# Kernel tuning notes

Hardware: AMD Instinct MI355X
Metric: run time of the kernel (lower is better)

Reference implementation:

```python
import jax, jax.numpy as jnp
from jax import lax

D_MODEL = 1024
BATCH = 32
SEQ = 256
DEPTH = 4
DEC_BATCH = 4
DEC_SEQ = 4096
PAST_LEN = 256

GRID_W = 64
N_EVEN = (DEPTH + 1) // 2
N_ODD = DEPTH // 2
EPS = 1e-6
NEG_INF = -1e30
A_HEADS = 8
A_KV_HEADS = 2
GQA_GROUP = A_HEADS // A_KV_HEADS
HEAD_DIM = 64
WINDOW = 128
BLOCK = 128
ROPE_BASE = 10000.0
B_HEADS = 4
B_DK = 64
B_DV = 128
GATE_RANK = 16
GATE_NORMALIZER = 16.0
GLA_CHUNK = 16
D_RNN = D_MODEL
RG_BLOCKS = 16
RG_BW = D_RNN // RG_BLOCKS
RG_C = 8.0
CONV_W = 4
D_FF = 2816
FFN_CONV_W = 3
A_Q = A_HEADS * HEAD_DIM
A_KV = A_KV_HEADS * HEAD_DIM
B_QK = B_HEADS * B_DK
B_V = B_HEADS * B_DV
EVEN_IN = A_Q + 2 * A_KV + 2 * B_QK + 2 * B_V + 2 * GATE_RANK
MIX_OUT = A_Q + B_V


def _rmsnorm(x, g):
    xf = x.astype(jnp.float32)
    y = xf * lax.rsqrt(jnp.mean(xf * xf, axis=-1, keepdims=True) + EPS)
    return (y * g.astype(jnp.float32)).astype(x.dtype)


def _modulation(cond, w_ada, b_ada):
    m = jax.nn.silu(cond) @ w_ada + b_ada
    return jnp.split(m[:, None, :], 6, axis=-1)


def _modulate(x, g, shift, scale):
    return _rmsnorm(x, g) * (1.0 + scale) + shift


def _dwconv(x, w, b):
    width = w.shape[0]
    left = width // 2
    t_len = x.shape[1]
    xp = jnp.pad(x, ((0, 0), (left, width - 1 - left), (0, 0)))
    out = xp[:, 0:t_len] * w[0]
    for k in range(1, width):
        out = out + xp[:, k:k + t_len] * w[k]
    return out + b


def _axial_rope_tables(t_len, dtype):
    rows = t_len // GRID_W
    row = jnp.repeat(jnp.arange(rows, dtype=jnp.float32), GRID_W)
    col = jnp.tile(jnp.arange(GRID_W, dtype=jnp.float32), rows)
    n_freq = HEAD_DIM // 4
    inv_freq = jnp.power(ROPE_BASE, -jnp.arange(n_freq, dtype=jnp.float32) / n_freq)
    ang_r = row[:, None, None] * inv_freq
    ang_c = col[:, None, None] * inv_freq
    return (jnp.cos(ang_r).astype(dtype), jnp.sin(ang_r).astype(dtype),
            jnp.cos(ang_c).astype(dtype), jnp.sin(ang_c).astype(dtype))


def _rot_half(t, cos, sin):
    n = t.shape[-1] // 2
    t1, t2 = t[..., :n], t[..., n:]
    return jnp.concatenate([t1 * cos - t2 * sin, t1 * sin + t2 * cos], axis=-1)


def _axial_rope(x, cos_r, sin_r, cos_c, sin_c):
    half = HEAD_DIM // 2
    return jnp.concatenate([_rot_half(x[..., :half], cos_r, sin_r),
                            _rot_half(x[..., half:], cos_c, sin_c)], axis=-1)


def _attn_context(q, k, v, sink):
    bsz, s_len = q.shape[0], q.shape[1]
    nq = s_len // BLOCK
    qb = (q * HEAD_DIM ** -0.5).reshape(bsz, nq, BLOCK, A_KV_HEADS, GQA_GROUP, HEAD_DIM).transpose(1, 0, 2, 3, 4, 5)
    sink_l = sink.astype(jnp.float32).reshape(A_KV_HEADS, GQA_GROUP)[None, :, :, None, None]

    def one_block(qblk):
        s = jnp.einsum('bqkgd,bskd->bkgqs', qblk, k, preferred_element_type=jnp.float32)
        logits = jnp.concatenate([s, jnp.broadcast_to(sink_l, s.shape[:-1] + (1,))], axis=-1)
        p = jax.nn.softmax(logits, axis=-1)[..., :-1].astype(v.dtype)
        return jnp.einsum('bkgqs,bskd->bqkgd', p, v)

    o = lax.map(one_block, qb)
    return o.transpose(1, 0, 2, 3, 4, 5).reshape(bsz, s_len, A_Q)


def _attn_latent(q, k, v, k_ctx, v_ctx, sink):
    bsz, t_len = q.shape[0], q.shape[1]
    nb = t_len // BLOCK
    qb = (q * HEAD_DIM ** -0.5).reshape(bsz, nb, BLOCK, A_KV_HEADS, GQA_GROUP, HEAD_DIM).transpose(1, 0, 2, 3, 4, 5)

    def neighbours(t):
        tb = jnp.pad(t, ((0, 0), (BLOCK, BLOCK), (0, 0), (0, 0))).reshape(bsz, nb + 2, BLOCK, A_KV_HEADS, HEAD_DIM)
        win = jnp.concatenate([tb[:, :-2], tb[:, 1:-1], tb[:, 2:]], axis=2)
        return win.transpose(1, 0, 2, 3, 4)

    kw, vw = neighbours(k), neighbours(v)
    qi = jnp.arange(BLOCK)[:, None]
    kj = jnp.arange(3 * BLOCK)[None, :]
    rel = kj - BLOCK - qi
    kpos = (jnp.arange(nb)[:, None, None] - 1) * BLOCK + kj[None]
    valid = (jnp.abs(rel) <= WINDOW)[None] & (kpos >= 0) & (kpos < t_len)
    sink_l = sink.astype(jnp.float32).reshape(A_KV_HEADS, GQA_GROUP)[None, :, :, None, None]

    def one_block(args):
        qblk, kblk, vblk, ok = args
        s_w = jnp.einsum('bqkgd,bskd->bkgqs', qblk, kblk, preferred_element_type=jnp.float32)
        s_w = jnp.where(ok[None, None, None], s_w, NEG_INF)
        s_c = jnp.einsum('bqkgd,bpkd->bkgqp', qblk, k_ctx, preferred_element_type=jnp.float32)
        snk = jnp.broadcast_to(sink_l, s_w.shape[:-1] + (1,))
        p = jax.nn.softmax(jnp.concatenate([s_w, s_c, snk], axis=-1), axis=-1).astype(v.dtype)
        return (jnp.einsum('bkgqs,bskd->bqkgd', p[..., :3 * BLOCK], vblk)
                + jnp.einsum('bkgqp,bpkd->bqkgd', p[..., 3 * BLOCK:-1], v_ctx))

    o = lax.map(one_block, (qb, kw, vw, valid))
    return o.transpose(1, 0, 2, 3, 4, 5).reshape(bsz, t_len, A_Q)


def _gla_chunked(q, k, v, log_a, s0):
    bsz, t_len, nh, dk = q.shape
    dv = v.shape[-1]
    n = t_len // GLA_CHUNK

    def chunks(t):
        return t.reshape(bsz, n, GLA_CHUNK, nh, t.shape[-1]).transpose(1, 0, 3, 2, 4).astype(jnp.float32)

    qc, kc, vc, lc = chunks(q), chunks(k), chunks(v), chunks(log_a)
    b = jnp.cumsum(lc, axis=3)
    causal = jnp.tril(jnp.ones((GLA_CHUNK, GLA_CHUNK), dtype=bool))[:, :, None]
    rel = b[..., :, None, :] - b[..., None, :, :]
    decay = jnp.exp(jnp.where(causal, rel, NEG_INF))
    scores = jnp.einsum('nbhid,nbhijd,nbhjd->nbhij', qc, decay, kc)
    o_intra = jnp.einsum('nbhij,nbhjv->nbhiv', scores, vc)
    b_last = b[..., -1:, :]
    q_in = qc * jnp.exp(b)
    k_in = kc * jnp.exp(b_last - b)
    a_chunk = jnp.exp(b_last[..., 0, :])

    def step(s, xs):
        qi, ki, vi, ai = xs
        o = jnp.einsum('bhcd,bhdv->bhcv', qi, s)
        s = ai[..., None] * s + jnp.einsum('bhcd,bhcv->bhdv', ki, vi)
        return s, o

    s_fin, o_inter = lax.scan(step, s0.astype(jnp.float32), (q_in, k_in, vc, a_chunk))
    o = (o_intra + o_inter).transpose(1, 0, 3, 2, 4).reshape(bsz, t_len, nh, dv)
    return o.astype(v.dtype), s_fin.astype(v.dtype)


def _gla_bidir(q, k, v, la_f, la_b, s0_f, s0_b):
    o_f, s_f = _gla_chunked(q, k, v, la_f, s0_f)
    o_b, s_b = _gla_chunked(q[:, ::-1], k[:, ::-1], v[:, ::-1], la_b[:, ::-1], s0_b)
    return o_f + o_b[:, ::-1], s_f, s_b


def _even_project(h, w_in, w_gate_f, b_gate_f, w_gate_b, b_gate_b):
    bsz, t_len = h.shape[0], h.shape[1]
    sizes = (A_Q, A_KV, A_KV, B_QK, B_QK, B_V, B_V, GATE_RANK, GATE_RANK)
    cuts = [sum(sizes[:n]) for n in range(1, len(sizes))]
    q_a, k_a, v_a, q_b, k_b, v_b, g_b, r_f, r_b = jnp.split(h @ w_in, cuts, axis=-1)
    q_a = q_a.reshape(bsz, t_len, A_HEADS, HEAD_DIM)
    k_a = k_a.reshape(bsz, t_len, A_KV_HEADS, HEAD_DIM)
    v_a = v_a.reshape(bsz, t_len, A_KV_HEADS, HEAD_DIM)
    q_b = q_b.reshape(bsz, t_len, B_HEADS, B_DK) * (B_DK ** -0.5)
    k_b = k_b.reshape(bsz, t_len, B_HEADS, B_DK)
    v_b = v_b.reshape(bsz, t_len, B_HEADS, B_DV)
    la_f = jax.nn.log_sigmoid((r_f @ w_gate_f + b_gate_f).astype(jnp.float32)).reshape(bsz, t_len, B_HEADS, B_DK) / GATE_NORMALIZER
    la_b = jax.nn.log_sigmoid((r_b @ w_gate_b + b_gate_b).astype(jnp.float32)).reshape(bsz, t_len, B_HEADS, B_DK) / GATE_NORMALIZER
    return q_a, k_a, v_a, q_b, k_b, v_b, g_b, la_f, la_b


def _even_output(o_a, o_b, g_b, gla_norm, w_out):
    bsz, t_len = o_a.shape[0], o_a.shape[1]
    o_b = _rmsnorm(o_b, gla_norm).reshape(bsz, t_len, B_V) * jax.nn.silu(g_b)
    return jnp.concatenate([o_a, o_b], axis=-1) @ w_out


def _even_context(h, w_in, sink, w_gate_f, b_gate_f, w_gate_b, b_gate_b, gla_norm, w_out):
    q_a, k_a, v_a, q_b, k_b, v_b, g_b, la_f, la_b = _even_project(h, w_in, w_gate_f, b_gate_f, w_gate_b, b_gate_b)
    o_a = _attn_context(q_a, k_a, v_a, sink)
    s0 = jnp.zeros((h.shape[0], B_HEADS, B_DK, B_DV), jnp.float32)
    o_b, s_f, s_b = _gla_bidir(q_b, k_b, v_b, la_f, la_b, s0, s0)
    return _even_output(o_a, o_b, g_b, gla_norm, w_out), k_a, v_a, s_f, s_b


def _even_latent(h, k_ctx, v_ctx, s0_f, s0_b, rope, w_in, sink, w_gate_f, b_gate_f, w_gate_b, b_gate_b, gla_norm, w_out):
    q_a, k_a, v_a, q_b, k_b, v_b, g_b, la_f, la_b = _even_project(h, w_in, w_gate_f, b_gate_f, w_gate_b, b_gate_b)
    q_a = _axial_rope(q_a, rope[0], rope[1], rope[2], rope[3])
    k_a = _axial_rope(k_a, rope[0], rope[1], rope[2], rope[3])
    o_a = _attn_latent(q_a, k_a, v_a, k_ctx, v_ctx, sink)
    o_b, _, _ = _gla_bidir(q_b, k_b, v_b, la_f, la_b, s0_f, s0_b)
    return _even_output(o_a, o_b, g_b, gla_norm, w_out)


def _block_diag(x, w, b):
    xb = x.reshape(x.shape[:-1] + (RG_BLOCKS, RG_BW))
    return jnp.einsum('btnd,nde->btne', xb, w).reshape(x.shape) + b


def _combine(left, right):
    a_l, u_l = left
    a_r, u_r = right
    return a_l * a_r, a_r * u_l + u_r


def _rglru(x, w_a, b_a, w_i, b_i, lam, h0):
    xf = x.astype(jnp.float32)
    r = jax.nn.sigmoid(_block_diag(xf, w_a, b_a))
    i = jax.nn.sigmoid(_block_diag(xf, w_i, b_i))
    log_a = RG_C * r * jax.nn.log_sigmoid(lam.astype(jnp.float32))
    a = jnp.exp(log_a)
    u = jnp.sqrt(-jnp.expm1(2.0 * log_a)) * (i * xf)
    a_cum, u_cum = lax.associative_scan(_combine, (a, u), axis=1)
    h = a_cum * h0.astype(jnp.float32)[:, None, :] + u_cum
    return h.astype(x.dtype)


def _odd_mixer(h, h0_f, h0_b, w_in, conv_w, conv_b, w_a, b_a, w_i, b_i, lam, w_out):
# ... rest of the reference not shown
```

## Files before the change

kernel.hip:

```cpp
#include <hip/hip_runtime.h>
#include <hip/hip_cooperative_groups.h>
#include <cstdio>
#include <cstdint>
#include <cstring>
namespace cg = cooperative_groups;

#ifndef COOP
#define COOP 1
#endif
#ifndef PROBE_GEMM2
#define PROBE_GEMM2 0
#endif
#ifndef PROBE
#define PROBE 0
#endif
#define PB(b) ((PROBE >> (b)) & 1)
#ifndef ONLYP
#define ONLYP -1
#endif
#define EN(x) (ONLYP < 0 || ONLYP == (x))

typedef unsigned short bf16_t;
#define LAS __attribute__((address_space(3)))
using bf16x8 = __attribute__((ext_vector_type(8))) short;
// ... 242 lines not shown

__device__ __forceinline__ void final_norm(const P& p) {
  const int tid = TID(), lane = tid & 63, wave = tid >> 6;
  float* X = p.out;
  const float* g = p.in[33];
  for (int row = BID() * 4 + wave; row < T_ALL; row += gridDim.x * 4) {
    float4* xr = (float4*)(X + (size_t)row * 1024);
    float4 v[4]; float ss = 0.f;
#pragma unroll
    for (int j = 0; j < 4; ++j) { v[j] = xr[lane + 64 * j]; ss += v[j].x * v[j].x + v[j].y * v[j].y + v[j].z * v[j].z + v[j].w * v[j].w; }
    ss = wave_sum(ss);
    const float rstd = 1.f / sqrtf(ss * (1.f / 1024.f) + 1e-6f);
#pragma unroll
    for (int j = 0; j < 4; ++j) {
      const float4 g4 = *(const float4*)(g + (lane + 64 * j) * 4);
      float4 o; o.x = v[j].x * rstd * g4.x; o.y = v[j].y * rstd * g4.y; o.z = v[j].z * rstd * g4.z; o.w = v[j].w * rstd * g4.w;
      xr[lane + 64 * j] = o;
    }
  }
}

struct GemmArgs {
  const bf16_t* A; int lda; const bf16_t* Bt; int K; int M; int NP;
  int m_off;
  bf16_t* o16;
  float* X;
  const float* gate;
  float* outk; float* outv; int jl; int dry;
  const float* cw; const float* cb; float* halo;
  const float* x0p; const float* x0s;
  unsigned* qctr;
};

template <int EPI>
__device__ __forceinline__ void gemm_epi(const GemmArgs& g, int m, int n, f32x4 a) {
  if (EPI == 0) {
    if (n < EV_IN) {
      uint2 o; o.x = pack2(a[0], a[1]); o.y = pack2(a[2], a[3]);
      *(uint2*)(g.o16 + (size_t)m * EV_IN + n) = o;
      if (m < T_PROMPT && n >= 512 && n < 768) {
        const int b = m >> 8, s = m & 255;
        float4 f; f.x = a[0]; f.y = a[1]; f.z = a[2]; f.w = a[3];
        if (n < 640) *(float4*)(g.outk + ((size_t)((b * 2 + g.jl) * 256 + s)) * 128 + (n - 512)) = f;
        else *(float4*)(g.outv + ((size_t)((b * 2 + g.jl) * 256 + s)) * 128 + (n - 640)) = f;
      }
    }
  } else if (EPI == 1) {
    float v0 = a[0], v1 = a[1], v2 = a[2], v3 = a[3];
    if (n < 1024) { v0 = gelu_tanh(v0); v1 = gelu_tanh(v1); v2 = gelu_tanh(v2); v3 = gelu_tanh(v3); }
    uint2 o; o.x = pack2(v0, v1); o.y = pack2(v2, v3);
    *(uint2*)(g.o16 + (size_t)m * 2048 + n) = o;
  } else if (EPI == 2) {
    const int t = g.m_off + m;
    const float4 gt = *(const float4*)(g.gate + tok_cond(t) * 6144 + n);
    float4* xp = (float4*)(g.X + (size_t)t * 1024 + n);
    float4 x = g.x0p ? (t < T_PROMPT ? *(const float4*)(g.x0p + (size_t)t * 1024 + n) : *(const float4*)(g.x0s + (size_t)(t - T_PROMPT) * 1024 + n)) : *xp;
    x.x += gt.x * a[0]; x.y += gt.y * a[1]; x.z += gt.z * a[2]; x.w += gt.w * a[3];
    if (!g.dry) *xp = x;
  } else {
    uint2 o; o.x = pack2(a[0], a[1]); o.y = pack2(a[2], a[3]);
    *(uint2*)(g.o16 + (size_t)m * DFF2 + n) = o;
  }
}


__device__ __forceinline__ void ffn_conv8(const float (&g0)[8], const float (&g1)[8], const float (&g2)[8], const float (&v0)[8], const float (&v1)[8], const float (&v2)[8],
                                          const float (&wg)[3][8], const float (&wv)[3][8], const float (&bg)[8], const float (&bv)[8], float (&o)[8]) {
#pragma unroll
  for (int e = 0; e < 8; ++e) {
    const float gc = bg[e] + g0[e] * wg[0][e] + g1[e] * wg[1][e] + g2[e] * wg[2][e];
    const float vc = bv[e] + v0[e] * wv[0][e] + v1[e] * wv[1][e] + v2[e] * wv[2][e];
    o[e] = fsilu(gc) * vc;
  }
}
__device__ __forceinline__ void ld8(const float* p, float (&x)[8]) {
  const float4 a = *(const float4*)p, b = *(const float4*)(p + 4);
  x[0] = a.x; x[1] = a.y; x[2] = a.z; x[3] = a.w; x[4] = b.x; x[5] = b.y; x[6] = b.z; x[7] = b.w;
}
__device__ __forceinline__ void ffn_load_w(const float* cw, const float* cb, int ch, float (&wg)[3][8], float (&wv)[3][8], float (&bg)[8], float (&bv)[8]) {
#pragma unroll
  for (int j = 0; j < 3; ++j) { ld8(cw + j * DFF2 + ch, wg[j]); ld8(cw + j * DFF2 + DFF + ch, wv[j]); }
  ld8(cb + ch, bg); ld8(cb + DFF + ch, bv);
}
__device__ __forceinline__ void ld8h(const bf16_t* p, float (&x)[8]) { unpack8(*(const uint4*)p, x); }
__device__ __forceinline__ void ffn_tile_epilogue(const GemmArgs& g, const bf16_t* Ut, int m0, int nt, int tid) {
  const int c8 = (tid & 7) * 8, ts = (tid >> 3) * 4;
  const int ch = nt * 64 + c8;
  float wg[3][8], wv[3][8], bg[8], bv[8];
  ffn_load_w(g.cw, g.cb, ch, wg, wv, bg, bv);
  int s0, len; tok_seq(m0, s0, len);
  const bool seq_start = (m0 == s0), seq_end = (m0 + 128 == s0 + len);
  float g0[8], g1[8], g2[8], v0[8], v1[8], v2[8];
  if (ts > 0) { ld8h(Ut + (ts - 1) * 136 + c8, g0); ld8h(Ut + (ts - 1) * 136 + 64 + c8, v0); }
  else {
#pragma unroll
    for (int e = 0; e < 8; ++e) { g0[e] = 0.f; v0[e] = 0.f; }
  }
  ld8h(Ut + ts * 136 + c8, g1); ld8h(Ut + ts * 136 + 64 + c8, v1);
#pragma unroll
  for (int ii = 0; ii < 4; ++ii) {
    const int t = ts + ii;
    if (t + 1 < 128) { ld8h(Ut + (t + 1) * 136 + c8, g2); ld8h(Ut + (t + 1) * 136 + 64 + c8, v2); }
    else {
#pragma unroll
      for (int e = 0; e < 8; ++e) { g2[e] = 0.f; v2[e] = 0.f; }
    }
    float o[8];
    ffn_conv8(g0, g1, g2, v0, v1, v2, wg, wv, bg, bv, o);
    const bool skip = (t == 0 && !seq_start) || (t == 127 && !seq_end);
    if (!skip) *(uint4*)(g.o16 + (size_t)(m0 + t) * DFF + ch) = pack8(o);
#pragma unroll
    for (int e = 0; e < 8; ++e) { g0[e] = g1[e]; g1[e] = g2[e]; v0[e] = v1[e]; v1[e] = v2[e]; }
  }
  if (tid < 128) {
    const int rs = tid >> 5, c4 = (tid & 31) * 4;
    const int row = rs < 2 ? rs : 124 + rs;
    const uint2 raw = *(const uint2*)(Ut + row * 136 + c4);
    *(float4*)(g.halo + ((size_t)((m0 >> 7) * 4 + rs)) * DFF2 + nt * 128 + c4) = make_float4(bflo(raw.x), bfhi(raw.x), bflo(raw.y), bfhi(raw.y));
  }
}
__device__ __forceinline__ void ffn_fixup(const P& p, int layer) {
  const float* HALO = (const float*)(p.ws + WS_STATES);
  bf16_t* ACT = (bf16_t*)(p.ws + WS_REGION);
  const float* cw = p.in[30] + (size_t)layer * 3 * DFF2;
  const float* cb = p.in[31] + (size_t)layer * DFF2;
  const int total = 191 * 2 * 352;
  for (int idx = BID() * 256 + TID(); idx < total; idx += gridDim.x * 256) {
    const int kg = idx % 352, r = idx / 352;
    const int side = r & 1, mt = r >> 1;
    const int tb = (mt + 1) * 128;
    const bool is_start = tb < T_PROMPT ? ((tb & 255) == 0) : (((tb - T_PROMPT) & 4095) == 0);
    if (is_start) continue;
    const int ch = kg * 8;
    const int hc = (ch >> 6) * 128 + (ch & 63);
    float wg[3][8], wv[3][8], bg[8], bv[8];
    ffn_load_w(cw, cb, ch, wg, wv, bg, bv);
    const float* r0 = HALO + ((size_t)(mt * 4 + (side == 0 ? 2 : 3))) * DFF2 + hc;
    const float* r1 = side == 0 ? HALO + ((size_t)(mt * 4 + 3)) * DFF2 + hc : HALO + ((size_t)((mt + 1) * 4 + 0)) * DFF2 + hc;
    const float* r2 = HALO + ((size_t)((mt + 1) * 4 + (side == 0 ? 0 : 1))) * DFF2 + hc;
    float g0[8], g1[8], g2[8], v0[8], v1[8], v2[8], o[8];
    ld8(r0, g0); ld8(r0 + 64, v0); ld8(r1, g1); ld8(r1 + 64, v1); ld8(r2, g2); ld8(r2 + 64, v2);
    ffn_conv8(g0, g1, g2, v0, v1, v2, wg, wv, bg, bv, o);
    const int t = side == 0 ? tb - 1 : tb;
    *(uint4*)(ACT + (size_t)t * DFF + ch) = pack8(o);
  }
}

__device__ __forceinline__ int gemm_fetch_tile(unsigned* qc, int q0, int nq) {
  for (int k = 0; k < 8; ++k) {
    const int qq = (q0 + k) & 7;
    const unsigned idx = __hip_atomic_fetch_add(qc + qq * 16, 1u, __ATOMIC_RELAXED, __HIP_MEMORY_SCOPE_AGENT);
    if (idx < (unsigned)nq) return qq * nq + (int)idx;
  }
  return -1;
}

template <int EPI>
__device__ __forceinline__ void gemm_phase(const GemmArgs& g, char* lds) {
  bf16_t* sAb = (bf16_t*)lds;
  LAS char* ldsl = (LAS char*)lds;
  bf16_t* sBb = sAb + 2 * 128 * 64;
  const int tid = TID(), lane = tid & 63, w = __builtin_amdgcn_readfirstlane(tid >> 6);
  const int wm = (w & 1) * 64, wn = (w >> 1) * 64;
  const int ntn = g.NP >> 7, ntm = g.M >> 7;
  const int KT = g.K >> 6;
  const int lrow = tid >> 3, lkc = (tid & 7) * 8;
  const int skc = ((tid & 7) ^ ((lrow >> 1) & 7)) * 8;
  const int band = 8 * ntn;
  const int nq = (ntm * ntn) >> 3;
  const int q0 = (int)((unsigned)__builtin_amdgcn_s_getreg((3 << 11) | 20) & 7u);
  volatile int* slot = (volatile int*)(lds - 16) + 2;
  if (tid == 0) *slot = gemm_fetch_tile(g.qctr, q0, nq);
  __syncthreads();
  int tile = __builtin_amdgcn_readfirstlane(*slot);
  while (tile >= 0) {
    const int bd = tile / band, within = tile - bd * band;
    const int nt = within >> 3, mt = bd * 8 + (within & 7);
    const int m0 = mt << 7, n0 = nt << 7;
    const bf16_t* gA = g.A + (size_t)(m0 + lrow) * g.lda + skc;
    const bf16_t* gB = g.Bt + (size_t)(n0 + lrow) * g.K + skc;
    const size_t sa32 = (size_t)32 * g.lda, sb32 = (size_t)32 * g.K;
    f32x4 acc[4][4];
#pragma unroll
    for (int a = 0; a < 4; ++a)
#pragma unroll
      for (int c = 0; c < 4; ++c) acc[a][c] = (f32x4){0.f, 0.f, 0.f, 0.f};
#define GLDS_TILE(kt_, buf_) do { \
      const bf16_t* a2_ = gA + (size_t)(kt_) * 64; const bf16_t* b2_ = gB + (size_t)(kt_) * 64; \
      LAS char* dA_ = ldsl + (buf_) * 16384 + w * 1024; LAS char* dB_ = ldsl + 32768 + (buf_) * 16384 + w * 1024; \
      _Pragma("unroll") for (int i_ = 0; i_ < 4; ++i_) { \
        __builtin_amdgcn_global_load_lds((const unsigned*)(a2_ + i_ * sa32), (LAS unsigned*)(dA_ + i_ * 4096), 16, 0, 0); \
        __builtin_amdgcn_global_load_lds((const unsigned*)(b2_ + i_ * sb32), (LAS unsigned*)(dB_ + i_ * 4096), 16, 0, 0); } } while (0)
    GLDS_TILE(0, 0);
    asm volatile("s_waitcnt vmcnt(0)" ::: "memory");
    __syncthreads();
    int nxt = -1;
    if (tid == 0) nxt = gemm_fetch_tile(g.qctr, q0, nq);
    for (int kt = 0; kt < KT; ++kt) {
      if (kt == 1 && tid == 0) *slot = nxt;
      const bf16_t* sA = sAb + (kt & 1) * (128 * 64);
      const bf16_t* sB = sBb + (kt & 1) * (128 * 64);
#pragma unroll
      for (int ks = 0; ks < 2; ++ks) {
        bf16x8 bfr[4], afr[4];
#pragma unroll
        for (int im = 0; im < 4; ++im) bfr[im] = frag_sw(sA, wm + im * 16, ks, lane);
#pragma unroll
        for (int jn = 0; jn < 4; ++jn) afr[jn] = frag_sw(sB, wn + jn * 16, ks, lane);
        if (ks == 0 && kt + 1 < KT) GLDS_TILE(kt + 1, (kt + 1) & 1);
        __builtin_amdgcn_s_setprio(1);
#pragma unroll
        for (int jn = 0; jn < 4; ++jn)
#pragma unroll
          for (int im = 0; im < 4; ++im) acc[jn][im] = mfma16(afr[jn], bfr[im], acc[jn][im]);
        __builtin_amdgcn_s_setprio(0);
      }
      asm volatile("s_waitcnt vmcnt(0)" ::: "memory");
      __syncthreads();
    }
#undef GLDS_TILE
    const int tile_next = __builtin_amdgcn_readfirstlane(*slot);
    if (EPI == 3) {
      bf16_t* Ut = (bf16_t*)lds;
#pragma unroll
      for (int jn = 0; jn < 4; ++jn)
#pragma unroll
        for (int im = 0; im < 4; ++im) {
          uint2 o; o.x = pack2(acc[jn][im][0], acc[jn][im][1]); o.y = pack2(acc[jn][im][2], acc[jn][im][3]);
          *(uint2*)(Ut + (wm + im * 16 + (lane & 15)) * 136 + wn + jn * 16 + (lane >> 4) * 4) = o;
        }
      __syncthreads();
      ffn_tile_epilogue(g, Ut, m0, nt, tid);
      __syncthreads();
    } else {
#pragma unroll
      for (int jn = 0; jn < 4; ++jn)
#pragma unroll
        for (int im = 0; im < 4; ++im)
          gemm_epi<EPI>(g, m0 + wm + im * 16 + (lane & 15), n0 + wn + jn * 16 + (lane >> 4) * 4, acc[jn][im]);
    }
    tile = tile_next;
  }
}

#define ATT_ROPE_OFF ((128 + 64 + 64 + 128) * 72 * 2)
__device__ __forceinline__ void attn_stage_rope(const P& p, char* lds) {
  const float* rope = (const float*)(p.ws + WS_ROPE);
  float* rl = (float*)(lds + ATT_ROPE_OFF);
  const int tid = TID();
  __syncthreads();
#pragma unroll
  for (int e = 0; e < 8; ++e) rl[tid + 256 * e] = rope[tid + 256 * e];
  __syncthreads();
}
__device__ __forceinline__ void rope16(float* x, const float* y, const float* rl, int idx, int sg) {
#pragma unroll
  for (int e = 0; e < 16; ++e) {
    const float2 cs = *(const float2*)(rl + (idx * 16 + e) * 2);
    x[e] = (sg & 1) ? (y[e] * cs.y + x[e] * cs.x) : (x[e] * cs.x - y[e] * cs.y);
  }
}
__device__ __forceinline__ void unpackf4(uint4 r, float* x) {
  x[0] = __uint_as_float(r.x); x[1] = __uint_as_float(r.y); x[2] = __uint_as_float(r.z); x[3] = __uint_as_float(r.w);
}
__device__ __forceinline__ void attn_item(const P& p, int item, int jl, char* lds) {
  bf16_t* Qs = (bf16_t*)lds; bf16_t* Ks = Qs + 128 * 72; bf16_t* VT = Ks + 64 * 72; bf16_t* Ps = VT + 64 * 72;
  const float* rl = (const float*)(lds + ATT_ROPE_OFF);
  const bf16_t* PJ = (const bf16_t*)(p.ws + WS_REGION);
  bf16_t* MIX = (bf16_t*)(p.ws + WS_H);
  const int tid = TID(), lane = tid & 63, w = tid >> 6;
  bool latent; int seq, q0, hq;
  if (item < 1024) { latent = true; hq = item & 7; int r = item >> 3; q0 = (r & 31) * 128; seq = r >> 5; }
  else { latent = false; int r = item - 1024; hq = r & 7; r >>= 3; q0 = (r & 1) * 128; seq = r >> 1; }
  const int tbase = latent ? T_PROMPT + seq * 4096 : seq * 256;
  const int kvh = hq >> 2;
  const int u_lo = latent ? (q0 >= 128 ? 0 : (128 - q0) >> 6) : 0;
  const int u_hi = latent ? ((4160 - q0) >> 6 < 5 ? (4160 - q0) >> 6 : 5) : 3;
  const int nw = u_hi - u_lo + 1;
  const int ntiles = latent ? nw + 4 : 4;
  const int krow = tid >> 2, ksg = tid & 3, vkey = tid & 63, vsg = tid >> 6;
  uint4 k0, k1, k2, k3, v0, v1, v2, v3;
  k0 = k1 = k2 = k3 = v0 = v1 = v2 = v3 = make_uint4(0u, 0u, 0u, 0u);
#define ATT_TILE(j_, mode_, kp0_) do { if (latent) { if ((j_) < nw) { mode_ = 0; kp0_ = q0 - 128 + 64 * (u_lo + (j_)); } else { mode_ = 2; kp0_ = ((j_) - nw) * 64; } } else { mode_ = 1; kp0_ = (j_) * 64; } } while (0)
#define ATT_LOAD(j_) do { int mode_, kp0_; ATT_TILE(j_, mode_, kp0_); \
    if (mode_ == 2) { \
      const float* ks_ = p.in[2] + ((size_t)(((seq * 2 + jl) * 256 + kp0_ + krow) * 2 + kvh)) * 64 + ksg * 16; \
      const float* vs_ = p.in[3] + ((size_t)(((seq * 2 + jl) * 256 + kp0_ + vkey) * 2 + kvh)) * 64 + vsg * 16; \
      k0 = *(const uint4*)(ks_); k1 = *(const uint4*)(ks_ + 4); k2 = *(const uint4*)(ks_ + 8); k3 = *(const uint4*)(ks_ + 12); \
      v0 = *(const uint4*)(vs_); v1 = *(const uint4*)(vs_ + 4); v2 = *(const uint4*)(vs_ + 8); v3 = *(const uint4*)(vs_ + 12); \
    } else { \
      const bf16_t* ks_ = PJ + (size_t)(tbase + kp0_ + krow) * EV_IN + 512 + kvh * 64; \
      const bf16_t* vs_ = PJ + (size_t)(tbase + kp0_ + vkey) * EV_IN + 640 + kvh * 64 + vsg * 16; \
      k0 = *(const uint4*)(ks_ + ksg * 16); k1 = *(const uint4*)(ks_ + ksg * 16 + 8); \
      if (mode_ == 0) { k2 = *(const uint4*)(ks_ + (ksg ^ 1) * 16); k3 = *(const uint4*)(ks_ + (ksg ^ 1) * 16 + 8); } \
      v0 = *(const uint4*)(vs_); v1 = *(const uint4*)(vs_ + 8); \
    } } while (0)
  ATT_LOAD(0);
  __syncthreads();
#pragma unroll
  for (int hh = 0; hh < 2; ++hh) {
    const int qr = krow + 64 * hh;
    const bf16_t* src = PJ + (size_t)(tbase + q0 + qr) * EV_IN + hq * 64;
    if (latent) {
      float x[16], y[16];
      unpack8(*(const uint4*)(src + ksg * 16), x); unpack8(*(const uint4*)(src + ksg * 16 + 8), x + 8);
      unpack8(*(const uint4*)(src + (ksg ^ 1) * 16), y); unpack8(*(const uint4*)(src + (ksg ^ 1) * 16 + 8), y + 8);
      const int pos = q0 + qr;
      rope16(x, y, rl, (ksg < 2) ? (pos >> 6) : (pos & 63), ksg);
      *(uint4*)(Qs + qr * 72 + ksg * 16) = pack8(x);
      *(uint4*)(Qs + qr * 72 + ksg * 16 + 8) = pack8(x + 8);
    } else {
      *(uint4*)(Qs + qr * 72 + ksg * 16) = *(const uint4*)(src + ksg * 16);
// ... 451 lines not shown
#pragma unroll
    for (int i = 0; i < 4; ++i) { za[i] = (f32x4){0.f, 0.f, 0.f, 0.f}; zi[i] = (f32x4){0.f, 0.f, 0.f, 0.f}; }
    __builtin_amdgcn_s_setprio(1);
#pragma unroll
    for (int ks = 0; ks < 2; ++ks) {
      const bf16x8 bx = frag_sw(XCb, 16 * w, ks, lane);
#pragma unroll
      for (int et = 0; et < 4; ++et) {
        za[et] = mfma16(frag_sw(WTa, et * 16, ks, lane), bx, za[et]);
        zi[et] = mfma16(frag_sw(WTi, et * 16, ks, lane), bx, zi[et]);
      }
    }
    __builtin_amdgcn_s_setprio(0);
    {
      const int i = 16 * w + (lane & 15);
#pragma unroll
      for (int et = 0; et < 4; ++et)
#pragma unroll
        for (int rp = 0; rp < 2; ++rp) {
          const int e = et * 16 + (lane >> 4) * 4 + 2 * rp;
          const f32x2_t zA = (f32x2_t){za[et][2 * rp], za[et][2 * rp + 1]} + (f32x2_t){bs[e], bs[e + 1]};
          const f32x2_t zI = (f32x2_t){zi[et][2 * rp], zi[et][2 * rp + 1]} + (f32x2_t){bs[64 + e], bs[64 + e + 1]};
          f32x2_t xa = zA * (-LOG2E), xi = zI * (-LOG2E);
          xa.x = fminf(xa.x, 60.f); xa.y = fminf(xa.y, 60.f); xi.x = fminf(xi.x, 60.f); xi.y = fminf(xi.y, 60.f);
          const f32x2_t ea = (f32x2_t){__builtin_amdgcn_exp2f(xa.x), __builtin_amdgcn_exp2f(xa.y)};
          const f32x2_t ei = (f32x2_t){__builtin_amdgcn_exp2f(xi.x), __builtin_amdgcn_exp2f(xi.y)};
          const f32x2_t pa = ea + 1.f, pi = ei + 1.f;
          const f32x2_t pp = pa * pi;
          const f32x2_t R = (f32x2_t){frcp(pp.x), frcp(pp.y)};
          const f32x2_t rr = pi * R, ig = pa * R;
          const f32x2_t la = rr * (f32x2_t){bs[128 + e], bs[128 + e + 1]};
          const f32x2_t t = la * (la * (la * (la * (la * 0.0083333338f + 0.041666668f) + 0.16666667f) + 0.5f) + 1.f);
          const f32x2_t em = -t * (t + 2.f);
          const unsigned int xraw = *(const unsigned int*)(XCb + sw_idx(i, e));
          const f32x2_t xc = (f32x2_t){bflo(xraw), bfhi(xraw)};
          const f32x2_t sq = (f32x2_t){__builtin_amdgcn_sqrtf(em.x), __builtin_amdgcn_sqrtf(em.y)};
          const f32x2_t av = t + 1.f, uv = sq * ig * xc;
          As[i * 65 + e] = av.x; As[i * 65 + e + 1] = av.y;
          Us[i * 65 + e] = uv.x; Us[i * 65 + e + 1] = uv.y;
        }
    }
    __syncthreads();
    float Ap = 1.f, Ua = 0.f;
    if (dir == 0) {
#pragma unroll
      for (int ii = 0; ii < 16; ++ii) { const float a = As[(16 * q + ii) * 65 + e_], u = Us[(16 * q + ii) * 65 + e_]; Ua = a * Ua + u; Ap *= a; }
    } else {
#pragma unroll
      for (int ii = 15; ii >= 0; --ii) { const float a = As[(16 * q + ii) * 65 + e_], u = Us[(16 * q + ii) * 65 + e_]; Ua = a * Ua + u; Ap *= a; }
    }
    segA[q * 64 + e_] = Ap; segU[q * 64 + e_] = Ua;
    __syncthreads();
    if (PASS == 0) {
      if (q == 0) {
        float A = 1.f, U = 0.f;
        if (dir == 0) { for (int s = 0; s < 4; ++s) { const float a = segA[s * 64 + e_], u = segU[s * 64 + e_]; U = a * U + u; A *= a; } }
        else { for (int s = 3; s >= 0; --s) { const float a = segA[s * 64 + e_], u = segU[s * 64 + e_]; U = a * U + u; A *= a; } }
        AGG[((size_t)(cgk * 2 + dir) * 2 + 0) * 1024 + ch] = A;
        AGG[((size_t)(cgk * 2 + dir) * 2 + 1) * 1024 + ch] = U;
      }
    } else {
      float hc = dir == 0 ? cin0 : cin1;
      if (dir == 0) {
        for (int s = 0; s < q; ++s) hc = segA[s * 64 + e_] * hc + segU[s * 64 + e_];
#pragma unroll
        for (int ii = 0; ii < 16; ++ii) { hc = As[(16 * q + ii) * 65 + e_] * hc + Us[(16 * q + ii) * 65 + e_]; hsum[ii] += hc; }
      } else {
        for (int s = 3; s > q; --s) hc = segA[s * 64 + e_] * hc + segU[s * 64 + e_];
#pragma unroll
        for (int ii = 15; ii >= 0; --ii) { hc = As[(16 * q + ii) * 65 + e_] * hc + Us[(16 * q + ii) * 65 + e_]; hsum[ii] += hc; }
      }
    }
  }
  if (PASS == 1) {
#pragma unroll
    for (int ii = 0; ii < 16; ++ii) {
      const int t = t0 + 16 * q + ii;
      const float gy = bf2f(PJ2[(size_t)t * 2048 + ch]);
      MIX[(size_t)t * 1024 + ch] = f2bf(gy * hsum[ii]);
    }
  }
}

__device__ __forceinline__ void rg_carry(const P& p, int jl) {
  const float* AGG = (const float*)(p.ws + WS_RGAGG);
  float* CARRY = (float*)(p.ws + WS_CARRY);
  for (int idx = BID() * 256 + TID(); idx < 36 * 2048; idx += gridDim.x * 256) {
    const int ch = idx & 1023, dir = (idx >> 10) & 1, sx = idx >> 11;
    const bool sample = sx < 4;
    const int sq = sample ? sx : sx - 4;
    const int chunk0 = sample ? 128 + sq * 64 : sq * 4;
    const int nch = sample ? 64 : 4;
    float h = sample ? p.in[5][((sq * 2 + jl) * 2 + dir) * 1024 + ch] : 0.f;
    for (int base = 0; base < nch; base += 4) {
      float A[4], U[4]; int cc[4];
#pragma unroll
      for (int k = 0; k < 4; ++k) {
        cc[k] = dir == 0 ? chunk0 + base + k : chunk0 + nch - 1 - (base + k);
        A[k] = AGG[((size_t)(cc[k] * 2 + dir) * 2 + 0) * 1024 + ch];
        U[k] = AGG[((size_t)(cc[k] * 2 + dir) * 2 + 1) * 1024 + ch];
      }
#pragma unroll
      for (int k = 0; k < 4; ++k) { CARRY[(size_t)(cc[k] * 2 + dir) * 1024 + ch] = h; h = A[k] * h + U[k]; }
    }
    if (!sample) p.out[OUT_RG + ((sq * 2 + jl) * 2 + dir) * 1024 + ch] = h;
  }
}

#define XB_TMO      128
#define XB_XCNT(j)  (256  + 64 * (j))
#define XB_XSUB(j)  (1280 + 64 * (j))
#define XB_XGEN(j)  (2304 + 64 * (j))
#define XB_TOP      3328
#define XB_TOPGEN   3392
#define XCD_BAR_WORDS 3456
#define XB_SPIN_CAP (1u << 22)
__device__ __forceinline__ unsigned xb_ld(unsigned* p)              { return __hip_atomic_load(p, __ATOMIC_RELAXED, __HIP_MEMORY_SCOPE_AGENT); }
__device__ __forceinline__ unsigned xb_add(unsigned* p, unsigned v) { return __hip_atomic_fetch_add(p, v, __ATOMIC_RELAXED, __HIP_MEMORY_SCOPE_AGENT); }
__device__ __forceinline__ unsigned xb_xcc_id() { return (unsigned)__builtin_amdgcn_s_getreg((3 << 11) | 20) & 0xFu; }
#define XB_SPIN(cond, bar) do { unsigned _sp = 0; while (cond) { __builtin_amdgcn_s_sleep(1); \
    if ((++_sp & 255u) == 0u) { if (xb_ld(&(bar)[XB_TMO])) break; if (_sp > XB_SPIN_CAP) { atomicAdd(&(bar)[XB_TMO], 1u); break; } } } } while (0)
struct XcdBarrier { unsigned* bar; unsigned x; volatile unsigned* st; };
__device__ __forceinline__ XcdBarrier xcd_barrier_post(unsigned* bar, volatile unsigned* st) {
  XcdBarrier b; b.bar = bar; b.x = xb_xcc_id(); b.st = st;
  if (threadIdx.x == 0) (void)xb_add(&bar[XB_XCNT(b.x)], 1u);
  return b;
}
__device__ __forceinline__ void xcd_barrier_complete(unsigned* bar, unsigned x, unsigned& nloc, unsigned& nx) {
  const unsigned G = gridDim.x * gridDim.y * gridDim.z;
  unsigned sum, cnt, mine, sp = 0u;
  for (;;) {
    sum = 0u; cnt = 0u; mine = 0u;
#pragma unroll
    for (unsigned j = 0; j < 16; ++j) { const unsigned c = xb_ld(&bar[XB_XCNT(j)]); sum += c; cnt += (c > 0u) ? 1u : 0u; mine = (j == x) ? c : mine; }
    if (sum == G) break;
    __builtin_amdgcn_s_sleep(1);
    if ((++sp & 255u) == 0u) { if (xb_ld(&bar[XB_TMO])) break; if (sp > XB_SPIN_CAP) { atomicAdd(&bar[XB_TMO], 1u); break; } }
  }
  nloc = mine > 0u ? mine : 1u; nx = cnt > 0u ? cnt : 1u;
}
__device__ __forceinline__ void xcd_barrier(const XcdBarrier& b) {
  asm volatile("s_waitcnt vmcnt(0)" ::: "memory");
  __syncthreads();
  if (threadIdx.x == 0) {
    unsigned* bar = b.bar;
    __builtin_amdgcn_s_waitcnt(0);
    unsigned nloc = b.st[0], nx = b.st[1];
    if (nloc == 0u) { xcd_barrier_complete(bar, b.x, nloc, nx); b.st[0] = nloc; b.st[1] = nx; }
    const unsigned old = xb_add(&bar[XB_XSUB(b.x)], 1u);
    const unsigned gen = old / nloc;
    if (old + 1u == (gen + 1u) * nloc) {
      __builtin_amdgcn_fence(__ATOMIC_RELEASE, "agent");
      asm volatile("s_waitcnt vmcnt(0)" ::: "memory");
      const unsigned og = xb_add(&bar[XB_TOP], 1u);
      const unsigned tg = og / nx;
      if (og + 1u == (tg + 1u) * nx) xb_add(&bar[XB_TOPGEN], 1u);
      else XB_SPIN(xb_ld(&bar[XB_TOPGEN]) == tg, bar);
      __builtin_amdgcn_fence(__ATOMIC_ACQUIRE, "agent");
      xb_add(&bar[XB_XGEN(b.x)], 1u);
      asm volatile("s_waitcnt vmcnt(0)" ::: "memory");
    } else {
      XB_SPIN(xb_ld(&bar[XB_XGEN(b.x)]) == gen, bar);
      __builtin_amdgcn_fence(__ATOMIC_ACQUIRE, "agent");
      asm volatile("s_waitcnt vmcnt(0)" ::: "memory");
    }
  }
  __syncthreads();
}

__device__ __forceinline__ void run_phase(const P& p, int ph, char* lds) {
  if (ph == 0) { if (EN(0)) phase0(p, lds); if (PB(6)) phase0(p, lds); return; }
  if (ph == NPH - 1) { if (EN(13)) final_norm(p); return; }
  int q = ph - 1, layer = 0;
  for (; layer < 4; ++layer) { if (q < 10) break; q -= 10; }
  const bool even = (layer & 1) == 0;
  const int jl = layer >> 1;
  const int nmix = 6;
  const float* mod_l = (const float*)(p.ws + WS_MOD) + layer * 5 * 6144;
  bf16_t* WB = (bf16_t*)(p.ws + WS_WB);
  bf16_t* H = (bf16_t*)(p.ws + WS_H);
  bf16_t* REG = (bf16_t*)(p.ws + WS_REGION);
  GemmArgs g;
  g.m_off = 0; g.o16 = REG; g.X = p.out; g.gate = mod_l; g.outk = p.out + OUT_K; g.outv = p.out + OUT_V; g.jl = jl; g.dry = 0; g.cw = nullptr; g.cb = nullptr; g.halo = nullptr; g.x0p = nullptr; g.x0s = nullptr; g.qctr = (unsigned*)(p.ws + WS_QCTR) + ph * 128;
  if (q == 0) {
    if (EN(1)) convert_weights(p, layer, lds);
    if (EN(1)) norm_rows(p, p.in[8] + layer * 1024, mod_l, 0, layer == 0);
    if (PB(6)) { convert_weights(p, layer, lds); norm_rows(p, p.in[8] + layer * 1024, mod_l, 0, layer == 0); }
    if (!even) {
      float* RGC = (float*)(p.ws + WS_RGC);
      for (int idx = BID() * 256 + TID(); idx < 2048; idx += gridDim.x * 256) RGC[idx] = 8.f * logsigf_(p.in[27][jl * 2048 + idx]);
    }
    return;
  }
  if (q == 1) {
    g.A = H; g.lda = 1024; g.Bt = WB + WB_IN; g.K = 1024; g.M = T_ALL;
    if (even) { g.NP = EV_INP; if (EN(2)) gemm_phase<0>(g, lds); } else { g.NP = 2048; if (EN(3)) gemm_phase<1>(g, lds); }
#if PROBE_GEMM2
    if (even) { gemm_phase<0>(g, lds); } else { gemm_phase<1>(g, lds); }
#endif
    return;
  }
  if (q == nmix - 1) {
    g.A = H; g.lda = 1024; g.Bt = WB + WB_OUT; g.K = 1024; g.M = T_ALL; g.NP = 1024; g.gate = mod_l + 2 * 1024;
    if (layer == 0) { g.x0p = p.in[0]; g.x0s = p.in[1]; }
    if (EN(4)) gemm_phase<2>(g, lds);
#if PROBE_GEMM2
    g.dry = p.pad + 1; gemm_phase<2>(g, lds);
#endif
    return;
  }
  if (q < nmix) {
    if (even) {
      if (q == 2) {
        for (int it = BID(); it < 1536; it += gridDim.x) { if (EN(6)) gla_pass1_item(p, it, jl, lds); if (PB(2)) gla_pass1_item(p, it, jl, lds); }
      } else if (q == 3) {
        attn_stage_rope(p, lds);
        for (int it = BID(); it < 2304 + 1536; it += gridDim.x) {
          if (it < 2304) { if (EN(7)) gla_pass2_item(p, it, jl); if (PB(8)) gla_pass2_item(p, it, jl, p.pad + 1); }
          else { if (EN(5)) attn_item(p, it - 2304, jl, lds); if (PB(1)) attn_item(p, it - 2304, jl, lds); }
        }
      } else {
        for (int it = BID(); it < 1536; it += gridDim.x) { if (EN(8)) gla_pass3_item(p, it, jl, lds); if (PB(3)) gla_pass3_item(p, it, jl, lds); }
      }
    } else {
      if (q == 2) { for (int it = BID(); it < 6144; it += gridDim.x) { if (EN(9)) rg_item<0>(p, it, jl, lds); if (PB(4)) rg_item<0>(p, it, jl, lds); } }
      else if (q == 3) { rg_carry(p, jl); if (PB(9)) rg_carry(p, jl); }
      else { for (int it = BID(); it < 6144; it += gridDim.x) { if (EN(10)) rg_item<1>(p, it, jl, lds); if (PB(4)) rg_item<1>(p, it, jl, lds); } }
    }
    return;
  }
  const int f = q - nmix;
  if (f == 0) { if (EN(1)) norm_rows(p, p.in[9] + layer * 1024, mod_l, 3, false); return; }
  if (f == 1) {
    g.A = H; g.lda = 1024; g.Bt = WB + WB_UP; g.K = 1024; g.M = T_ALL; g.NP = DFF2;
    g.cw = p.in[30] + (size_t)layer * 3 * DFF2; g.cb = p.in[31] + (size_t)layer * DFF2; g.halo = (float*)(p.ws + WS_STATES);
    if (EN(12)) gemm_phase<3>(g, lds);
#if PROBE_GEMM2
    gemm_phase<3>(g, lds);
#endif
  } else if (f == 2) {
    if (EN(11)) ffn_fixup(p, layer);
    if (PB(10)) ffn_fixup(p, layer);
  } else {
    g.A = REG; g.lda = DFF; g.Bt = WB + WB_DOWN; g.K = DFF; g.M = T_ALL; g.NP = 1024;
    g.m_off = 0; g.gate = mod_l + 5 * 1024;
    if (EN(4)) gemm_phase<2>(g, lds);
#if PROBE_GEMM2
    g.dry = p.pad + 1; gemm_phase<2>(g, lds);
#endif
  }
}

__global__ void __launch_bounds__(256, 2) mega(P p) {
  extern __shared__ __attribute__((aligned(16))) char lds_raw[];
  char* lds = lds_raw + 16;
  XcdBarrier xb;
  if (p.coop) {
    volatile unsigned* st = (volatile unsigned*)lds_raw;
    if (threadIdx.x == 0) { st[0] = 0u; st[1] = 0u; st[2] = 0u; st[3] = 0u; }
    __syncthreads();
    xb = xcd_barrier_post((unsigned*)(p.ws + WS_BAR), st);
  }
  for (int ph = p.ph_lo; ph < p.ph_hi; ++ph) {
    run_phase(p, ph, lds);
    if (p.coop && ph + 1 < p.ph_hi) {
      if (ph == p.ph_lo) cg::this_grid().sync();
      else { xcd_barrier(xb); if (PB(7)) xcd_barrier(xb); }
    }
  }
}

extern "C" void kernel_launch(void* const* d_in, const int* in_sizes, int n_in, void* d_out, int out_size, void* d_ws, size_t ws_size,
                              hipStream_t stream) {
  static int grid = 0;
  if (!grid) {
    int dev = 0, cus = 0, per_cu = 0;
    (void)hipGetDevice(&dev);
    (void)hipDeviceGetAttribute(&cus, hipDeviceAttributeMultiprocessorCount, dev);
    (void)hipFuncSetAttribute((const void*)mega, hipFuncAttributeMaxDynamicSharedMemorySize, LDS_BYTES);
    (void)hipOccupancyMaxActiveBlocksPerMultiprocessor(&per_cu, (const void*)mega, 256, LDS_BYTES);
    if (per_cu < 1) per_cu = 1;
    if (per_cu > 2) per_cu = 2;
    grid = cus * per_cu;
    if (ws_size < WS_END) fprintf(stderr, "kernel_launch: workspace too small: %zu < %llu\n", ws_size, (unsigned long long)WS_END);
  }
  P p;
  memset(&p, 0, sizeof(p));
  for (int i = 0; i < 34; ++i) p.in[i] = (const float*)d_in[i];
  p.out = (float*)d_out; p.ws = (unsigned char*)d_ws;
#if COOP
  (void)hipMemsetAsync((char*)d_ws + WS_BAR, 0, 16384 + 32768, stream);
  p.ph_lo = 0; p.ph_hi = NPH; p.coop = 1;
  void* args[] = {&p};
  hipError_t e = hipLaunchCooperativeKernel((const void*)mega, dim3(grid), dim3(256), args, LDS_BYTES, stream);
  if (e != hipSuccess) fprintf(stderr, "cooperative launch failed: %s (grid %d)\n", hipGetErrorString(e), grid);
#else
  for (int ph = 0; ph < NPH; ++ph) {
    p.ph_lo = ph; p.ph_hi = ph + 1; p.coop = 0;
    hipLaunchKernelGGL(mega, dim3(grid), dim3(256), LDS_BYTES, stream, p);
  }
#endif
}
```

Baseline: 5.067 ms.

## Parallelize RG-LRU carry scan across chunk groups and keep FFN epilogue tile in fp32

The RG-LRU carry pass for latent sequences used to walk 64 chunks serially in each thread. It now splits them into 8 groups per channel, composes each group's affine aggregates, combines the group prefixes through LDS, and then writes the carries in parallel. Prompt sequences keep the short serial scan. Separately, the FFN GEMM epilogue stages its tile in fp32 rather than bf16, which removes pack/unpack work and rounding of the conv inputs but doubles LDS footprint and traffic.

```diff
diff --git a/kernel.hip b/kernel.hip
--- a/kernel.hip
+++ b/kernel.hip
@@ -348,8 +348,7 @@
   for (int j = 0; j < 3; ++j) { ld8(cw + j * DFF2 + ch, wg[j]); ld8(cw + j * DFF2 + DFF + ch, wv[j]); }
   ld8(cb + ch, bg); ld8(cb + DFF + ch, bv);
 }
-__device__ __forceinline__ void ld8h(const bf16_t* p, float (&x)[8]) { unpack8(*(const uint4*)p, x); }
-__device__ __forceinline__ void ffn_tile_epilogue(const GemmArgs& g, const bf16_t* Ut, int m0, int nt, int tid) {
+__device__ __forceinline__ void ffn_tile_epilogue(const GemmArgs& g, const float* Ut, int m0, int nt, int tid) {
   const int c8 = (tid & 7) * 8, ts = (tid >> 3) * 4;
   const int ch = nt * 64 + c8;
   float wg[3][8], wv[3][8], bg[8], bv[8];
@@ -357,16 +356,16 @@
   int s0, len; tok_seq(m0, s0, len);
   const bool seq_start = (m0 == s0), seq_end = (m0 + 128 == s0 + len);
   float g0[8], g1[8], g2[8], v0[8], v1[8], v2[8];
-  if (ts > 0) { ld8h(Ut + (ts - 1) * 136 + c8, g0); ld8h(Ut + (ts - 1) * 136 + 64 + c8, v0); }
+  if (ts > 0) { ld8(Ut + (ts - 1) * 132 + c8, g0); ld8(Ut + (ts - 1) * 132 + 64 + c8, v0); }
   else {
 #pragma unroll
     for (int e = 0; e < 8; ++e) { g0[e] = 0.f; v0[e] = 0.f; }
   }
-  ld8h(Ut + ts * 136 + c8, g1); ld8h(Ut + ts * 136 + 64 + c8, v1);
+  ld8(Ut + ts * 132 + c8, g1); ld8(Ut + ts * 132 + 64 + c8, v1);
 #pragma unroll
   for (int ii = 0; ii < 4; ++ii) {
     const int t = ts + ii;
-    if (t + 1 < 128) { ld8h(Ut + (t + 1) * 136 + c8, g2); ld8h(Ut + (t + 1) * 136 + 64 + c8, v2); }
+    if (t + 1 < 128) { ld8(Ut + (t + 1) * 132 + c8, g2); ld8(Ut + (t + 1) * 132 + 64 + c8, v2); }
     else {
 #pragma unroll
       for (int e = 0; e < 8; ++e) { g2[e] = 0.f; v2[e] = 0.f; }
@@ -381,8 +380,7 @@
   if (tid < 128) {
     const int rs = tid >> 5, c4 = (tid & 31) * 4;
     const int row = rs < 2 ? rs : 124 + rs;
-    const uint2 raw = *(const uint2*)(Ut + row * 136 + c4);
-    *(float4*)(g.halo + ((size_t)((m0 >> 7) * 4 + rs)) * DFF2 + nt * 128 + c4) = make_float4(bflo(raw.x), bfhi(raw.x), bflo(raw.y), bfhi(raw.y));
+    *(float4*)(g.halo + ((size_t)((m0 >> 7) * 4 + rs)) * DFF2 + nt * 128 + c4) = *(const float4*)(Ut + row * 132 + c4);
   }
 }
 __device__ __forceinline__ void ffn_fixup(const P& p, int layer) {
@@ -487,13 +485,13 @@
 #undef GLDS_TILE
     const int tile_next = __builtin_amdgcn_readfirstlane(*slot);
     if (EPI == 3) {
-      bf16_t* Ut = (bf16_t*)lds;
+      float* Ut = (float*)lds;
 #pragma unroll
       for (int jn = 0; jn < 4; ++jn)
 #pragma unroll
         for (int im = 0; im < 4; ++im) {
-          uint2 o; o.x = pack2(acc[jn][im][0], acc[jn][im][1]); o.y = pack2(acc[jn][im][2], acc[jn][im][3]);
-          *(uint2*)(Ut + (wm + im * 16 + (lane & 15)) * 136 + wn + jn * 16 + (lane >> 4) * 4) = o;
+          float4 f; f.x = acc[jn][im][0]; f.y = acc[jn][im][1]; f.z = acc[jn][im][2]; f.w = acc[jn][im][3];
+          *(float4*)(Ut + (wm + im * 16 + (lane & 15)) * 132 + wn + jn * 16 + (lane >> 4) * 4) = f;
         }
       __syncthreads();
       ffn_tile_epilogue(g, Ut, m0, nt, tid);
@@ -1111,28 +1109,49 @@
   }
 }
 
-__device__ __forceinline__ void rg_carry(const P& p, int jl) {
+__device__ __forceinline__ void rg_carry(const P& p, int jl, char* lds) {
   const float* AGG = (const float*)(p.ws + WS_RGAGG);
   float* CARRY = (float*)(p.ws + WS_CARRY);
-  for (int idx = BID() * 256 + TID(); idx < 36 * 2048; idx += gridDim.x * 256) {
-    const int ch = idx & 1023, dir = (idx >> 10) & 1, sx = idx >> 11;
-    const bool sample = sx < 4;
-    const int sq = sample ? sx : sx - 4;
-    const int chunk0 = sample ? 128 + sq * 64 : sq * 4;
-    const int nch = sample ? 64 : 4;
-    float h = sample ? p.in[5][((sq * 2 + jl) * 2 + dir) * 1024 + ch] : 0.f;
-    for (int base = 0; base < nch; base += 4) {
-      float A[4], U[4]; int cc[4];
-#pragma unroll
-      for (int k = 0; k < 4; ++k) {
-        cc[k] = dir == 0 ? chunk0 + base + k : chunk0 + nch - 1 - (base + k);
-        A[k] = AGG[((size_t)(cc[k] * 2 + dir) * 2 + 0) * 1024 + ch];
-        U[k] = AGG[((size_t)(cc[k] * 2 + dir) * 2 + 1) * 1024 + ch];
-      }
-#pragma unroll
-      for (int k = 0; k < 4; ++k) { CARRY[(size_t)(cc[k] * 2 + dir) * 1024 + ch] = h; h = A[k] * h + U[k]; }
-    }
-    if (!sample) p.out[OUT_RG + ((sq * 2 + jl) * 2 + dir) * 1024 + ch] = h;
+  float* agA = (float*)lds; float* agU = agA + 256;
+  const int tid = TID();
+  for (int it = BID(); it < 256; it += gridDim.x) {
+    const int cgp = it & 31, dir = (it >> 5) & 1, sq = it >> 6;
+    const int cl = tid & 31, g = tid >> 5;
+    const int ch = cgp * 32 + cl;
+    const int chunk0 = 128 + sq * 64;
+    float A[8], U[8]; int cc[8];
+#pragma unroll
+    for (int j = 0; j < 8; ++j) {
+      const int k = g * 8 + j;
+      cc[j] = dir == 0 ? chunk0 + k : chunk0 + 63 - k;
+      A[j] = AGG[((size_t)(cc[j] * 2 + dir) * 2 + 0) * 1024 + ch];
+      U[j] = AGG[((size_t)(cc[j] * 2 + dir) * 2 + 1) * 1024 + ch];
+    }
+    float a = 1.f, u = 0.f;
+#pragma unroll
+    for (int j = 0; j < 8; ++j) { u = A[j] * u + U[j]; a *= A[j]; }
+    __syncthreads();
+    agA[g * 32 + cl] = a; agU[g * 32 + cl] = u;
+    __syncthreads();
+    float h = p.in[5][((sq * 2 + jl) * 2 + dir) * 1024 + ch];
+    for (int gg = 0; gg < g; ++gg) h = agA[gg * 32 + cl] * h + agU[gg * 32 + cl];
+#pragma unroll
+    for (int j = 0; j < 8; ++j) { CARRY[(size_t)(cc[j] * 2 + dir) * 1024 + ch] = h; h = A[j] * h + U[j]; }
+  }
+  for (int idx = BID() * 256 + tid; idx < 32 * 2048; idx += gridDim.x * 256) {
+    const int ch = idx & 1023, dir = (idx >> 10) & 1, sq = idx >> 11;
+    const int chunk0 = sq * 4;
+    float h = 0.f;
+    float A[4], U[4]; int cc[4];
+#pragma unroll
+    for (int k = 0; k < 4; ++k) {
+      cc[k] = dir == 0 ? chunk0 + k : chunk0 + 3 - k;
+      A[k] = AGG[((size_t)(cc[k] * 2 + dir) * 2 + 0) * 1024 + ch];
+      U[k] = AGG[((size_t)(cc[k] * 2 + dir) * 2 + 1) * 1024 + ch];
+    }
+#pragma unroll
+    for (int k = 0; k < 4; ++k) { CARRY[(size_t)(cc[k] * 2 + dir) * 1024 + ch] = h; h = A[k] * h + U[k]; }
+    p.out[OUT_RG + ((sq * 2 + jl) * 2 + dir) * 1024 + ch] = h;
   }
 }
 
@@ -1253,7 +1272,7 @@
       }
     } else {
       if (q == 2) { for (int it = BID(); it < 6144; it += gridDim.x) { if (EN(9)) rg_item<0>(p, it, jl, lds); if (PB(4)) rg_item<0>(p, it, jl, lds); } }
-      else if (q == 3) { rg_carry(p, jl); if (PB(9)) rg_carry(p, jl); }
+      else if (q == 3) { rg_carry(p, jl, lds); }
       else { for (int it = BID(); it < 6144; it += gridDim.x) { if (EN(10)) rg_item<1>(p, it, jl, lds); if (PB(4)) rg_item<1>(p, it, jl, lds); } }
     }
     return;
```

Measured after the change: 5.029 ms. No clear change (-0.7%).
